# Performance work log

Hardware: AMD Instinct MI355X
Metric: run time of the kernel (lower is better)

## Reference

```python
import math
import jax, jax.numpy as jnp
from jax import lax
import numpy as np

D_MODEL = 1024
BATCH = 4
SEQ = 8192
DEPTH = 2

GRID_W = 64
CTX_LEN = 256
HY_CH = 512
HY_ORDER = 2
HY_EMB = 33
HY_BANDS = (HY_EMB - 1) // 2
HY_FFN = 64
HY_SHORT = 3
HY_DECAY_MIN = math.log(100.0) / 1.5
HY_DECAY_MAX = math.log(100.0) / 0.3
NA_HEADS = 8
NA_HD = 64
NA_WIN_R = 8
NA_WIN_C = 16
NA_QCB = 16
NA_KCB = 32
MLA_HEADS = 8
MLA_Q_RANK = 384
MLA_KV_RANK = 256
MLA_NOPE = 64
MLA_ROPE = 32
MLA_V = 96
ROPE_THETA = 10000.0
Q_BLOCK = 128
FN_CH = 256
FN_GROUPS = 4
FN_GD = FN_CH // FN_GROUPS
D_FF = 4 * D_MODEL
N_EVEN = (DEPTH + 1) // 2
N_ODD = DEPTH // 2
ALPHA = (2.0 * DEPTH) ** 0.25
OUT_SCALE = (8.0 * DEPTH) ** -0.25
LN_EPS = 1e-5


def _norm_stats(x):
    xf = x.astype(jnp.float32)
    mu = jnp.mean(xf, -1, keepdims=True)
    var = jnp.mean(jnp.square(xf - mu), -1, keepdims=True)
    return (xf - mu) * lax.rsqrt(var + LN_EPS)


def _layer_norm(x, g, b):
    return (_norm_stats(x) * g + b).astype(x.dtype)


def _modulate(x, shift, scale):
    return (_norm_stats(x) * (1.0 + scale) + shift).astype(x.dtype)


def _rms_norm(x, g):
    xf = x.astype(jnp.float32)
    y = xf * lax.rsqrt(jnp.mean(jnp.square(xf), -1, keepdims=True) + LN_EPS)
    return (y * g).astype(x.dtype)


def _mlp(h, w1, w2):
    return jnp.square(jax.nn.relu(h @ w1)) @ w2


def _dense_attention(q, k, v, scale):
    s = jnp.einsum('bhqd,bhkd->bhqk', q, k).astype(jnp.float32) * scale
    p = jax.nn.softmax(s, axis=-1).astype(v.dtype)
    return jnp.einsum('bhqk,bhkd->bhqd', p, v)


def _short_conv(u, w):
    L = u.shape[1]
    up = jnp.pad(u, ((0, 0), (1, 1), (0, 0)))
    return up[:, :L] * w[0] + up[:, 1:L + 1] * w[1] + up[:, 2:] * w[2]


def _hyena_filters(L, w1, b1, freq, w2, b2, w3, log_decay):
    pos = jnp.arange(L, dtype=jnp.float32)
    t = pos / max(L - 1, 1)
    w = 2.0 * math.pi * pos / L
    f = jnp.linspace(1e-4, HY_BANDS - 1, HY_BANDS, dtype=jnp.float32)
    ang = w[:, None] * f[None, :]
    z = jnp.concatenate([t[:, None], jnp.cos(ang), -jnp.sin(ang)], -1).astype(w1.dtype)
    hid = jnp.sin(freq * (z @ w1 + b1))
    hid = jnp.sin(freq * (hid @ w2 + b2))
    h = hid @ w3
    decay = jnp.exp(-t[:, None] * jnp.exp(log_decay.astype(jnp.float32)))
    return h * decay.astype(h.dtype)


def _bidir_long_conv(z, h_fwd, h_bwd, skip):
    L = z.shape[1]
    filt = jnp.concatenate([h_fwd, jnp.zeros_like(h_fwd[:1]), h_bwd[:0:-1]], 0)
    zf = jnp.fft.rfft(z.astype(jnp.float32), n=2 * L, axis=1)
    hf = jnp.fft.rfft(filt.astype(jnp.float32), n=2 * L, axis=0)
    y = jnp.fft.irfft(zf * hf[None], n=2 * L, axis=1)[:, :L]
    return (y + z.astype(jnp.float32) * skip.astype(jnp.float32)).astype(z.dtype)


def _hyena(u, conv_w, w1, b1, freq, w2, b2, w3, log_decay, skip):
    L = u.shape[1]
    x1, x2, v = jnp.split(_short_conv(u, conv_w), 3, axis=-1)
    h = _hyena_filters(L, w1, b1, freq, w2, b2, w3, log_decay).reshape(L, HY_ORDER, 2, HY_CH)
    z = x1 * _bidir_long_conv(v, h[:, 0, 0], h[:, 0, 1], skip[0])
    return x2 * _bidir_long_conv(z, h[:, 1, 0], h[:, 1, 1], skip[1])


def _natten(q, k, v, kc, vc, rpb):
    B, L, _ = q.shape
    rows = L // GRID_W
    kr = min(NA_WIN_R, rows)
    shp = (B, rows, GRID_W, NA_HEADS, NA_HD)
    qg, kg, vg = q.reshape(shp), k.reshape(shp), v.reshape(shp)
    ncb = GRID_W // NA_QCB
    qcol = np.arange(GRID_W).reshape(ncb, NA_QCB)
    cs = np.clip(qcol - NA_WIN_C // 2, 0, GRID_W - NA_WIN_C)
    kb = np.clip(np.arange(ncb) * NA_QCB - NA_WIN_C // 2, 0, GRID_W - NA_KCB)
    kcol = kb[:, None] + np.arange(NA_KCB)[None, :]
    col_mask = (kcol[:, None, :] >= cs[..., None]) & (kcol[:, None, :] < cs[..., None] + NA_WIN_C)
    dc_idx = np.clip(kcol[:, None, :] - qcol[..., None] + NA_WIN_C - 1, 0, 2 * NA_WIN_C - 2)
    rpb_c = rpb[:, :, dc_idx]
    scale = NA_HD ** -0.5
    nlat = kr * NA_KCB

    def row_fn(r):
        rs = jnp.clip(r - kr // 2, 0, rows - kr)
        k_blk = lax.dynamic_slice_in_dim(kg, rs, kr, axis=1)[:, :, kcol]
        v_blk = lax.dynamic_slice_in_dim(vg, rs, kr, axis=1)[:, :, kcol]
        q_row = qg[:, r].reshape(B, ncb, NA_QCB, NA_HEADS, NA_HD)
        s_lat = jnp.einsum('bjqhd,brjkhd->bhjqrk', q_row, k_blk).astype(jnp.float32) * scale
        dr = rs + jnp.arange(kr) - r + NA_WIN_R - 1
        bias = jnp.take(rpb_c, dr, axis=1).transpose(0, 2, 3, 1, 4).astype(jnp.float32)
        s_lat = jnp.where(col_mask[:, :, None, :], s_lat + bias, -jnp.inf)
        s_lat = s_lat.reshape(B, NA_HEADS, ncb, NA_QCB, nlat)
        s_ctx = jnp.einsum('bjqhd,bkhd->bhjqk', q_row, kc).astype(jnp.float32) * scale
        p = jax.nn.softmax(jnp.concatenate([s_lat, s_ctx], -1), axis=-1).astype(v.dtype)
        p_lat = p[..., :nlat].reshape(B, NA_HEADS, ncb, NA_QCB, kr, NA_KCB)
        o = jnp.einsum('bhjqrk,brjkhd->bjqhd', p_lat, v_blk) + jnp.einsum('bhjqk,bkhd->bjqhd', p[..., nlat:], vc)
        return o.reshape(B, GRID_W, NA_HEADS * NA_HD)

    out = lax.map(row_fn, jnp.arange(rows))
    return out.transpose(1, 0, 2, 3).reshape(B, L, NA_HEADS * NA_HD)


def _mixer_ab(h, hc, need_ctx, w_in, w_out, conv_w, w1, b1, freq, w2, b2, w3, log_decay, skip, rpb):
    B, L, _ = h.shape
    Lc = hc.shape[1]
    n_hy = 3 * HY_CH
    na_w = NA_HEADS * NA_HD
    hy_args = (conv_w, w1, b1, freq, w2, b2, w3, log_decay, skip)
    u = h @ w_in
    q, k, v = jnp.split(u[..., n_hy:], 3, axis=-1)
    if need_ctx:
        uc = hc @ w_in
        kvc = uc[..., n_hy + na_w:]
    else:
        kvc = hc @ w_in[:, n_hy + na_w:]
    kc, vc = jnp.split(kvc, 2, axis=-1)
    kc = kc.reshape(B, Lc, NA_HEADS, NA_HD)
    vc = vc.reshape(B, Lc, NA_HEADS, NA_HD)
    y_hy = _hyena(u[..., :n_hy], *hy_args)
    y_na = _natten(q, k, v, kc, vc, rpb)
    yl = jnp.concatenate([y_hy, y_na], -1) @ w_out
    if not need_ctx:
        return yl, None
    qc = uc[..., n_hy:n_hy + na_w].reshape(B, Lc, NA_HEADS, NA_HD).transpose(0, 2, 1, 3)
    yc_na = _dense_attention(qc, kc.transpose(0, 2, 1, 3), vc.transpose(0, 2, 1, 3), NA_HD ** -0.5)
    yc_na = yc_na.transpose(0, 2, 1, 3).reshape(B, Lc, na_w)
    yc_hy = _hyena(uc[..., :n_hy], *hy_args)
    yc = jnp.concatenate([yc_hy, yc_na], -1) @ w_out
    return yl, yc


def _axial_rope_tables(L):
    t = jnp.arange(L, dtype=jnp.int32)
    rows = (t // GRID_W).astype(jnp.float32)
    cols = (t % GRID_W).astype(jnp.float32)
    half = MLA_ROPE // 2
    inv = ROPE_THETA ** (-jnp.arange(0, half, 2, dtype=jnp.float32) / half)
    ar = rows[:, None] * inv[None, :]
    ac = cols[:, None] * inv[None, :]
    ang = jnp.concatenate([ar, ar, ac, ac], -1)
    return jnp.cos(ang), jnp.sin(ang)


def _rotate(x, cos, sin):
    qd = MLA_ROPE // 4
    xf = x.astype(jnp.float32)
    a, b, c2, d = xf[..., :qd], xf[..., qd:2 * qd], xf[..., 2 * qd:3 * qd], xf[..., 3 * qd:]
    rot = jnp.concatenate([-b, a, -d, c2], -1)
    return (xf * cos + rot * sin).astype(x.dtype)


def _mla_q(cq, g, w_uq, rope):
    B, L, _ = cq.shape
    q = (_rms_norm(cq, g) @ w_uq).reshape(B, L, MLA_HEADS, MLA_NOPE + MLA_ROPE)
    q_nope, q_pe = q[..., :MLA_NOPE], q[..., MLA_NOPE:]
    if rope is not None:
        q_pe = _rotate(q_pe, *rope)
    return jnp.concatenate([q_nope, q_pe], -1).transpose(0, 2, 1, 3)


def _mla_kv(ckv, kpe, g, w_ukv, rope):
    B, L, _ = ckv.shape
    kv = (_rms_norm(ckv, g) @ w_ukv).reshape(B, L, MLA_HEADS, MLA_NOPE + MLA_V)
    k_nope, v = kv[..., :MLA_NOPE], kv[..., MLA_NOPE:]
    if rope is not None:
        kpe = _rotate(kpe, *rope)
    k_pe = jnp.broadcast_to(kpe[:, :, None, :], (B, L, MLA_HEADS, MLA_ROPE))
    k = jnp.concatenate([k_nope, k_pe], -1)
    return k.transpose(0, 2, 1, 3), v.transpose(0, 2, 1, 3)


def _mla_blocked_attention(q, k, v, kc, vc):
    B, H, L, dq = q.shape
    nb = L // Q_BLOCK
    scale = dq ** -0.5
    qb = q.reshape(B, H, nb, Q_BLOCK, dq).transpose(2, 0, 1, 3, 4)

    def block(qi):
        s = jnp.concatenate([jnp.einsum('bhqd,bhkd->bhqk', qi, k), jnp.einsum('bhqd,bhkd->bhqk', qi, kc)], -1)
        p = jax.nn.softmax(s.astype(jnp.float32) * scale, axis=-1).astype(v.dtype)
        return jnp.einsum('bhqk,bhkd->bhqd', p[..., :L], v) + jnp.einsum('bhqk,bhkd->bhqd', p[..., L:], vc)

    o = lax.map(block, qb)
    return o.transpose(1, 0, 3, 2, 4).reshape(B, L, H * MLA_V)


def _fnet(u, g, b):
    B, L, _ = u.shape
    ug = _layer_norm(u.reshape(B, L, FN_GROUPS, FN_GD), g.reshape(FN_GROUPS, FN_GD), b.reshape(FN_GROUPS, FN_GD))
    y = jnp.fft.fft2(ug.astype(jnp.float32), axes=(1, 3), norm='ortho').real
    return y.astype(u.dtype).reshape(B, L, FN_CH)


def _mixer_cd(h, hc, need_ctx, w_in, w_out, q_norm, w_uq, kv_norm, w_ukv, fn_g, fn_b):
    B, L, _ = h.shape
    Lc = hc.shape[1]
    o_kv = MLA_Q_RANK
    o_pe = o_kv + MLA_KV_RANK
    o_fn = o_pe + MLA_ROPE
    cos, sin = _axial_rope_tables(L)
    u = h @ w_in
    q = _mla_q(u[..., :o_kv], q_norm, w_uq, (cos[:, None, :], sin[:, None, :]))
    k, v = _mla_kv(u[..., o_kv:o_pe], u[..., o_pe:o_fn], kv_norm, w_ukv, (cos, sin))
    kvc = hc @ w_in[:, o_kv:o_fn]
    kc, vc = _mla_kv(kvc[..., :MLA_KV_RANK], kvc[..., MLA_KV_RANK:], kv_norm, w_ukv, None)
# ... rest of the reference not shown
```

## Files before the change

### kernel.hip

```cpp
#include <hip/hip_runtime.h>
#include <hip/hip_cooperative_groups.h>
#include <cstdio>
namespace cg = cooperative_groups;

#define DI __device__ __forceinline__
typedef unsigned short u16;
typedef unsigned int u32;
using bf16x8 = __attribute__((ext_vector_type(8))) short;
using f32x4 = __attribute__((ext_vector_type(4))) float;
using f32x16 = __attribute__((ext_vector_type(16))) float;
using U4 = __attribute__((ext_vector_type(4))) unsigned int;
using U2 = __attribute__((ext_vector_type(2))) unsigned int;
using F4 = __attribute__((ext_vector_type(4))) float;
#define mk4(a, b, c, d) (U4{(u32)(a), (u32)(b), (u32)(c), (u32)(d)})
#define mk2(a, b) (U2{(u32)(a), (u32)(b)})
#define mkf4(a, b, c, d) (F4{(a), (b), (c), (d)})

constexpr int NB = 4, SEQL = 8192, LC = 256;
constexpr int NLAT = NB * SEQL;
constexpr int NCTX = NB * LC;
constexpr int R = NLAT + NCTX;
constexpr int LT = SEQL + LC;
constexpr float ALPHA = 1.4142135623730951f;
constexpr float LN_EPS = 1e-5f;
constexpr float LOG2E = 1.4426950408889634f;

constexpr size_t O_WT_ABIN = 0;
constexpr size_t O_WT_ABOUT = O_WT_ABIN + 3072ull * 1024 * 2;
constexpr size_t O_WT_W1 = O_WT_ABOUT + 1024ull * 1024 * 2;
constexpr size_t O_WT_W2 = O_WT_W1 + 2ull * 4096 * 1024 * 2;
constexpr size_t O_WT_CDIN = O_WT_W2 + 2ull * 4096 * 1024 * 2;
constexpr size_t O_WT_CDOUT = O_WT_CDIN + 1024ull * 1024 * 2;
constexpr size_t O_WT_UQ = O_WT_CDOUT + 1024ull * 1024 * 2;
constexpr size_t O_WT_UKV = O_WT_UQ + 768ull * 384 * 2;
constexpr size_t O_MOD = O_WT_UKV + 1280ull * 256 * 2;
constexpr size_t O_TCTX = O_MOD + 2ull * 5 * 6144 * 4;
constexpr size_t O_S = (O_TCTX + 2ull * 512 * 512 * 2 + 255) & ~(size_t)255;
constexpr size_t O_D = O_S + (size_t)R * 1024 * 4;
constexpr size_t O_HBUF = O_D;
constexpr size_t O_UQK = O_D + (size_t)R * 1024 * 2;
constexpr size_t O_VT0 = O_UQK + (size_t)R * 1024 * 2;
constexpr size_t O_UHYT = O_VT0 + 4ull * 512 * LT * 2;
constexpr size_t O_TLAT = O_UHYT + 4ull * 1536 * LT * 2;
constexpr size_t O_ZT = O_D;
constexpr size_t O_YNA = O_D + 4ull * 512 * LT * 2;
constexpr size_t O_YHYT = O_UQK;
constexpr size_t O_A1 = O_UQK;
constexpr size_t O_U1 = O_UQK;
constexpr size_t O_Q = O_U1 + (size_t)R * 1024 * 2;
constexpr size_t O_KB = O_Q + (size_t)NLAT * 768 * 2;
constexpr size_t O_VT1 = O_KB + 32ull * LT * 96 * 2;
constexpr size_t O_XT = O_VT1 + 32ull * LT * 96 * 2;
constexpr size_t O_Y1 = O_D;
constexpr size_t WS_NEED = O_A1 + (size_t)R * 4096 * 2;
static_assert(WS_NEED <= 536870912ull, "ws too large");
static_assert(O_TLAT + 2ull * 512 * 16384 * 2 <= WS_NEED, "l0 region");
static_assert(O_XT + 1024ull * 16384 * 2 <= WS_NEED, "l1 region");

constexpr int SMEM_BYTES = 73728 + 1024;

struct Params {
  const float *x, *c, *ctx, *c_ctx, *mod_w, *mod_b, *ln_g, *ln_b, *mlp_w1, *mlp_w2, *ab_w_in, *ab_w_out, *hy_conv_w,
      *hy_w1, *hy_b1, *hy_freq, *hy_w2, *hy_b2, *hy_w3, *hy_log_decay, *hy_skip, *na_rpb, *cd_w_in, *cd_w_out,
      *mla_q_norm, *mla_w_uq, *mla_kv_norm, *mla_w_ukv, *fn_g, *fn_b;
  float* out;
  char* ws;
};

DI int tidx() { int t = __builtin_amdgcn_workitem_id_x(); asm volatile("" : "+v"(t)); return t; }
DI int bidx() { int b = __builtin_amdgcn_workgroup_id_x(); asm volatile("" : "+s"(b)); return b; }
DI char* wsp(const Params& p) { char* w = p.ws; asm volatile("" : "+s"(w)); return w; }

DI u16 f2bf(float x) {
  u32 u = __float_as_uint(x);
  u += 0x7fffu + ((u >> 16) & 1u);
  return (u16)(u >> 16);
}
DI float bf2f(u16 h) { return __uint_as_float(((u32)h) << 16); }
DI u32 pack2(float a, float b) { return (u32)f2bf(a) | ((u32)f2bf(b) << 16); }
DI float wave_sum(float v) {
#pragma unroll
  for (int o = 32; o >= 1; o >>= 1) v += __shfl_xor(v, o);
  return v;
}
DI f32x4 mfma16(bf16x8 a, bf16x8 b, f32x4 c) { return __builtin_amdgcn_mfma_f32_16x16x32_bf16(a, b, c, 0, 0, 0); }
DI f32x16 mfma32(bf16x8 a, bf16x8 b, f32x16 c) { return __builtin_amdgcn_mfma_f32_32x32x16_bf16(a, b, c, 0, 0, 0); }

DI const float* modp(const Params& p, int l, int bidx) { return (const float*)(wsp(p) + O_MOD) + ((size_t)l * 5 + bidx) * 6144; }
DI int bidx_of(int m) { return m < NLAT ? (m >> 13) : 4; }
DI void bs_of(int m, int& b, int& s) {
  if (m < NLAT) { b = m >> 13; s = m & 8191; }
  else { int t = m - NLAT; b = t >> 8; s = SEQL + (t & 255); }
}

constexpr int BK = 64, LROW = BK + 8;
constexpr int STAGE_U16 = 2 * 128 * LROW;

struct ALoadRow {
  const u16* A; int lda; U4 r0, r1, r2, r3;
  DI void fetch(int m0, int k0, int tid) {
    const u16* base = A + (size_t)(m0 + (tid >> 3)) * lda + k0 + (tid & 7) * 8;
    r0 = *(const U4*)(base);
    r1 = *(const U4*)(base + (size_t)32 * lda);
    r2 = *(const U4*)(base + (size_t)64 * lda);
    r3 = *(const U4*)(base + (size_t)96 * lda);
  }
  DI void commit(u16* sA, int tid) {
    u16* d = sA + (tid >> 3) * LROW + (tid & 7) * 8;
    *(U4*)(d) = r0; *(U4*)(d + 32 * LROW) = r1; *(U4*)(d + 64 * LROW) = r2; *(U4*)(d + 96 * LROW) = r3;
  }
};

// ... 48 lines not shown
    return mk4(pack2(v0, v1), pack2(v2, v3), pack2(v4, v5), pack2(v6, v7));
  }
  int k_, kk_;
  DI void fetch(int m0, int k0, int tid) { k_ = m0 + (tid >> 3); kk_ = k0 + (tid & 7) * 8; }
  DI void commit(u16* sA, int tid) {
    u16* d = sA + (tid >> 3) * LROW + (tid & 7) * 8;
    __builtin_amdgcn_sched_barrier(0);
    *(U4*)(d) = gen(k_, kk_);
    __builtin_amdgcn_sched_barrier(0);
    *(U4*)(d + 32 * LROW) = gen(k_ + 32, kk_);
    __builtin_amdgcn_sched_barrier(0);
    *(U4*)(d + 64 * LROW) = gen(k_ + 64, kk_);
    __builtin_amdgcn_sched_barrier(0);
    *(U4*)(d + 96 * LROW) = gen(k_ + 96, kk_);
    __builtin_amdgcn_sched_barrier(0);
  }
};

struct BLoadRow {
  const u16* B; int ldb; U4 r0, r1, r2, r3;
  DI void fetch(int n0, int k0, int tid) {
    const u16* base = B + (size_t)(n0 + (tid >> 3)) * ldb + k0 + (tid & 7) * 8;
    r0 = *(const U4*)(base);
    r1 = *(const U4*)(base + (size_t)32 * ldb);
    r2 = *(const U4*)(base + (size_t)64 * ldb);
    r3 = *(const U4*)(base + (size_t)96 * ldb);
  }
  DI void commit(u16* sB, int tid) {
    u16* d = sB + (tid >> 3) * LROW + (tid & 7) * 8;
    *(U4*)(d) = r0; *(U4*)(d + 32 * LROW) = r1; *(U4*)(d + 64 * LROW) = r2; *(U4*)(d + 96 * LROW) = r3;
  }
};

template <class AL, class EP>
DI void gemm_tile(AL& al, const u16* __restrict__ Bt, int ldb, int K, int m0, int n0, EP& ep, char* smem) {
  const int tid = tidx(), lane = tid & 63, w = tid >> 6, wm = w >> 1, wn = w & 1, r16 = lane & 15, g = lane >> 4;
  u16* sbase = (u16*)smem;
  f32x4 acc[4][4];
#pragma unroll
  for (int i = 0; i < 4; ++i)
#pragma unroll
    for (int j = 0; j < 4; ++j) acc[i][j] = f32x4{0.f, 0.f, 0.f, 0.f};
  BLoadRow bl; bl.B = Bt; bl.ldb = ldb;
  al.fetch(m0, 0, tid);
  bl.fetch(n0, 0, tid);
  __syncthreads();
  al.commit(sbase, tid);
  bl.commit(sbase + 128 * LROW, tid);
  __syncthreads();
  const int nk = K / BK;
  for (int kt = 0; kt < nk; ++kt) {
    u16* sA = sbase + (kt & 1) * STAGE_U16;
    u16* sB = sA + 128 * LROW;
    if (kt + 1 < nk) { al.fetch(m0, (kt + 1) * BK, tid); bl.fetch(n0, (kt + 1) * BK, tid); }
#pragma unroll
    for (int ks = 0; ks < 2; ++ks) {
      bf16x8 a[4], b[4];
#pragma unroll
      for (int i = 0; i < 4; ++i) a[i] = *(const bf16x8*)(sA + (wm * 64 + i * 16 + r16) * LROW + ks * 32 + g * 8);
#pragma unroll
      for (int j = 0; j < 4; ++j) b[j] = *(const bf16x8*)(sB + (wn * 64 + j * 16 + r16) * LROW + ks * 32 + g * 8);
#pragma unroll
      for (int i = 0; i < 4; ++i)
#pragma unroll
        for (int j = 0; j < 4; ++j) acc[i][j] = mfma16(a[i], b[j], acc[i][j]);
    }
    if (kt + 1 < nk) {
      u16* nA = sbase + ((kt + 1) & 1) * STAGE_U16;
      al.commit(nA, tid);
      bl.commit(nA + 128 * LROW, tid);
    }
    __syncthreads();
  }
#pragma unroll
  for (int i = 0; i < 4; ++i)
#pragma unroll
    for (int j = 0; j < 4; ++j) ep.apply(m0 + wm * 64 + i * 16 + g * 4, n0 + wn * 64 + j * 16 + r16, acc[i][j]);
}

struct EpWin0 {
  u16 *uhyT, *uqk, *vT;
  DI void apply(int mb, int n, f32x4 v) {
    int b, s; bs_of(mb, b, s);
    if (n < 1536) {
      U2 o = mk2(pack2(v[0], v[1]), pack2(v[2], v[3]));
      *(U2*)(uhyT + ((size_t)(b * 1536 + n)) * LT + s) = o;
    } else if (n < 2560) {
#pragma unroll
      for (int r = 0; r < 4; ++r) uqk[(size_t)(mb + r) * 1024 + (n - 1536)] = f2bf(v[r]);
    } else {
      U2 o = mk2(pack2(v[0], v[1]), pack2(v[2], v[3]));
      *(U2*)(vT + ((size_t)(b * 512 + (n - 2560))) * LT + s) = o;
    }
  }
};
struct EpResid {
  const float* xlat; const float* xctx; float* S; const float* mod; int goff;
  DI void apply(int mb, int n, f32x4 v) {
    float gt = mod[(size_t)bidx_of(mb) * 6144 + goff + n];
#pragma unroll
    for (int r = 0; r < 4; ++r) {
      int m = mb + r;
      float xi = (m < NLAT) ? xlat[(size_t)m * 1024 + n] : xctx[(size_t)(m - NLAT) * 1024 + n];
      S[(size_t)m * 1024 + n] = ALPHA * xi + gt * v[r];
    }
  }
};
struct EpRelu2 {
  u16* a1;
  DI void apply(int mb, int n, f32x4 v) {
#pragma unroll
    for (int r = 0; r < 4; ++r) { float t = fmaxf(v[r], 0.f); a1[(size_t)(mb + r) * 4096 + n] = f2bf(t * t); }
  }
};
struct EpPlain {
  u16* dst; int ld;
  DI void apply(int mb, int n, f32x4 v) {
#pragma unroll
    for (int r = 0; r < 4; ++r) dst[(size_t)(mb + r) * ld + n] = f2bf(v[r]);
  }
};
struct EpQ {
  u16* q; const float* srow; int m0;
  DI void apply(int mb, int n, f32x4 v) {
    int hc = n % 96;
    float val[4], par[4];
#pragma unroll
    for (int r = 0; r < 4; ++r) { val[r] = v[r] * srow[mb - m0 + r]; par[r] = __shfl_xor(val[r], 8); }
    if (hc >= 64) {
      int i = hc - 64, axis = i >> 4, second = (i >> 3) & 1, idx = i & 7;
      float inv = exp2f(-(float)idx * (13.287712379549449f / 8.f));
#pragma unroll
      for (int r = 0; r < 4; ++r) {
        int s = (mb + r) & 8191;
        float pos = (float)(axis ? (s & 63) : (s >> 6));
        float sn, cs; sincosf(pos * inv, &sn, &cs);
        val[r] = second ? (val[r] * cs + par[r] * sn) : (val[r] * cs - par[r] * sn);
      }
    }
    const float qs = 0.10206207261596575f * LOG2E;
#pragma unroll
    for (int r = 0; r < 4; ++r) q[(size_t)(mb + r) * 768 + n] = f2bf(val[r] * qs);
  }
};
struct EpKV {
  u16 *kb, *vT; const float* srow; int m0;
  DI void apply(int mb, int n, f32x4 v) {
    int hh = n / 160, cc = n % 160;
    int b, s; bs_of(mb, b, s);
    float val[4];
#pragma unroll
    for (int r = 0; r < 4; ++r) val[r] = v[r] * srow[mb - m0 + r];
    if (cc < 64) {
#pragma unroll
      for (int r = 0; r < 4; ++r) kb[((size_t)(b * 8 + hh) * LT + s + r) * 96 + cc] = f2bf(val[r]);
    } else {
      U2 o = mk2(pack2(val[0], val[1]), pack2(val[2], val[3]));
      *(U2*)(vT + ((size_t)((b * 8 + hh) * 96 + (cc - 64))) * LT + s) = o;
    }
  }
};
struct EpFnet {
  u16* y1;
  DI void apply(int mb, int n, f32x4 v) {
    int b = n >> 8, ch = n & 255;
    const float sc = 0.0013810679320049757f;
#pragma unroll
    for (int r = 0; r < 4; ++r) y1[((size_t)(b * 8192 + mb + r)) * 1024 + 768 + ch] = f2bf(v[r] * sc);
  }
};

DI void rms_rows(const u16* A, int lda, int K, int m0, float* srow) {
  int tid = tidx(), row = tid >> 1, half = tid & 1;
  const u16* a = A + (size_t)(m0 + row) * lda + half * (K / 2);
  float ss = 0.f;
  for (int k = 0; k < K / 2; k += 8) {
    U4 q = *(const U4*)(a + k);
    u32 w[4] = {q.x, q.y, q.z, q.w};
#pragma unroll
    for (int e = 0; e < 4; ++e) { float lo = __uint_as_float(w[e] << 16), hi = __uint_as_float(w[e] & 0xffff0000u); ss += lo * lo + hi * hi; }
  }
  ss += __shfl_xor(ss, 1);
  if (half == 0) srow[row] = rsqrtf(ss / (float)K + LN_EPS);
}

DI void tr_tile(const float* src, int K, int N, int Nvalid, u16* dst, const float* gk, int tile, char* smem) {
  float* t = (float*)smem;
  int ntn = N / 64, kt = tile / ntn, nt = tile % ntn, k0 = kt * 64, n0 = nt * 64, tid = tidx();
#pragma unroll
  for (int ps = 0; ps < 4; ++ps) {
    int i = ps * 16 + (tid >> 4), j = (tid & 15) * 4;
    F4 v = mkf4(0.f, 0.f, 0.f, 0.f);
    if (n0 + j < Nvalid) v = *(const F4*)(src + (size_t)(k0 + i) * Nvalid + n0 + j);
    float sc = gk ? gk[k0 + i] : 1.f;
    t[i * 65 + j] = v.x * sc; t[i * 65 + j + 1] = v.y * sc; t[i * 65 + j + 2] = v.z * sc; t[i * 65 + j + 3] = v.w * sc;
  }
// ... 518 lines not shown
        O[d] = mfma32(__builtin_bit_cast(bf16x8, q), pf[kk], O[d]);
      }
    }
    if (kt + 1 < NKT) MLA_COMMIT(sb + ((kt + 1) & 1) * MLA_STAGE);
    __syncthreads();
  }
  float l = lrun + __shfl_xor(lrun, 32);
  float inv = 1.f / l;
#pragma unroll
  for (int d = 0; d < 3; ++d)
#pragma unroll
    for (int i4 = 0; i4 < 4; ++i4) {
      int dd = 32 * d + 8 * i4 + 4 * h2;
      U2 o = mk2(pack2(O[d][4 * i4] * inv, O[d][4 * i4 + 1] * inv), pack2(O[d][4 * i4 + 2] * inv, O[d][4 * i4 + 3] * inv));
      *(U2*)(Y1 + (size_t)qrow * 1024 + h * 96 + dd) = o;
    }
}

DI void kpe_item(const Params& p, int it) {
  const int tid = tidx();
  const u16* u1 = (const u16*)(wsp(p) + O_U1);
  u16* kbuf = (u16*)(wsp(p) + O_KB);
#pragma unroll
  for (int ps = 0; ps < 8; ++ps) {
    int m = it * 64 + ps * 8 + (tid >> 5), i = tid & 31;
    float v = bf2f(u1[(size_t)m * 1024 + 640 + i]);
    float pr = bf2f(u1[(size_t)m * 1024 + 640 + (i ^ 8)]);
    int b, s; bs_of(m, b, s);
    float o = v;
    if (m < NLAT) {
      int axis = i >> 4, second = (i >> 3) & 1, idx = i & 7;
      float inv = exp2f(-(float)idx * (13.287712379549449f / 8.f));
      float pos = (float)(axis ? (s & 63) : (s >> 6));
      float sn, cs; sincosf(pos * inv, &sn, &cs);
      o = second ? (v * cs + pr * sn) : (v * cs - pr * sn);
    }
    u16 ob = f2bf(o);
#pragma unroll
    for (int hh = 0; hh < 8; ++hh) kbuf[((size_t)(b * 8 + hh) * LT + s) * 96 + 64 + i] = ob;
  }
}

DI void fnet1_item(const Params& p, char* smem, int it) {
  const int tid = tidx();
  float* xs = (float*)smem;
  float* ct = xs + 64 * 257;
  float* st = ct + 64;
  const u16* u1 = (const u16*)(wsp(p) + O_U1);
  u16* XT = (u16*)(wsp(p) + O_XT);
  const int m0 = it * 64;
  if (tid < 64) { float sn, cs; sincosf(6.283185307179586f * (float)tid / 64.f, &sn, &cs); ct[tid] = cs; st[tid] = sn; }
  for (int e = tid; e < 64 * 256; e += 256) {
    int tok = e >> 8, ch = e & 255;
    xs[tok * 257 + ch] = bf2f(u1[(size_t)(m0 + tok) * 1024 + 672 + ch]);
  }
  __syncthreads();
  const int tok = tid & 63, gq = tid >> 6;
  float xr[64];
  {
    float* xp = xs + tok * 257 + gq * 64;
    float s = 0.f;
#pragma unroll
    for (int jj = 0; jj < 64; ++jj) { xr[jj] = xp[jj]; s += xr[jj]; }
    float mu = s * (1.f / 64.f), q2 = 0.f;
#pragma unroll
    for (int jj = 0; jj < 64; ++jj) { float d = xr[jj] - mu; q2 += d * d; }
    float rstd = rsqrtf(q2 * (1.f / 64.f) + LN_EPS);
#pragma unroll
    for (int jj = 0; jj < 64; ++jj) xr[jj] = (xr[jj] - mu) * rstd * p.fn_g[gq * 64 + jj] + p.fn_b[gq * 64 + jj];
  }
  const int b = m0 >> 13, t = (m0 & 8191) + tok;
  for (int mm = 0; mm < 64; ++mm) {
    float c = 0.f, s = 0.f;
#pragma unroll
    for (int jj = 0; jj < 64; ++jj) { int idx = (mm * jj) & 63; c += xr[jj] * ct[idx]; s += xr[jj] * st[idx]; }
    size_t n = (size_t)(b * 256 + gq * 64 + mm);
    XT[n * 16384 + t] = f2bf(c);
    XT[n * 16384 + 8192 + t] = f2bf(s);
  }
}

#ifndef STAGE_LIMIT
#define STAGE_LIMIT 99
#endif

__global__ void __launch_bounds__(256, 2) mega(Params p) {
  cg::grid_group grid = cg::this_grid();
  __shared__ __attribute__((aligned(16))) char smem[SMEM_BYTES];
  char* ws = wsp(p);
  const int nblk = gridDim.x, bid = bidx();
  float* S = (float*)(ws + O_S);
  u16* hbuf = (u16*)(ws + O_HBUF);

  phase_prep(p, smem);
  grid.sync();
  phase_ln<true, false, true>(p, R, nullptr, nullptr, nullptr, false, 0, 0, 1024);
  grid.sync();

  for (int l = 0; l < 2; ++l) {
    const int rows = (l == 0) ? R : NLAT;
    const float* mod = modp(p, l, 0);
    if (l == 0) {
      {
        ALoadRow al; al.A = hbuf; al.lda = 1024;
        EpWin0 ep; ep.uhyT = (u16*)(ws + O_UHYT); ep.uqk = (u16*)(ws + O_UQK); ep.vT = (u16*)(ws + O_VT0);
        const int ntile = (R / 128) * 24;
        for (int t = bid; t < ntile; t += nblk) gemm_tile(al, (const u16*)(ws + O_WT_ABIN), 1024, 1024, (t / 24) * 128, (t % 24) * 128, ep, smem);
      }
      grid.sync();
      {
        const int n_toep = 1024, n_na = 4096, n_nac = 128, n_tc = 512;
        for (int it = bid; it < n_toep + n_na + n_nac + n_tc; it += nblk) {
          __syncthreads();
          int t = it;
          if (t < n_toep) { toep_item(p, smem, 0, t >> 1, t & 1); continue; }
          t -= n_toep;
          u16* Pw = (u16*)smem + (tidx() >> 6) * (16 * 520);
          if (t < n_na) { int b = t >> 10, r = (t >> 3) & 127, h = t & 7; natten_wave(p, Pw, b, h, true, r, tidx() >> 6, 0); continue; }
          t -= n_na;
          if (t < n_nac) { int b = t >> 5, h = (t >> 2) & 7, q4 = t & 3; natten_wave(p, Pw, b, h, false, 0, 0, q4 * 4 + (tidx() >> 6)); continue; }
          t -= n_nac;
          toep_ctx_item(p, smem, 0, t);
        }
      }
      grid.sync();
      {
        for (int it = bid; it < 1024 + 512; it += nblk) {
          __syncthreads();
          if (it < 1024) toep_item(p, smem, 1, it >> 1, it & 1);
          else toep_ctx_item(p, smem, 1, it - 1024);
        }
      }
      grid.sync();
      {
        ALoadMix al; al.YT = (const u16*)(ws + O_YHYT); al.YN = (const u16*)(ws + O_YNA);
        EpResid ep; ep.xlat = p.x; ep.xctx = p.ctx; ep.S = S; ep.mod = mod; ep.goff = 2048;
        const int ntile = (R / 128) * 8;
        for (int t = bid; t < ntile; t += nblk) gemm_tile(al, (const u16*)(ws + O_WT_ABOUT), 1024, 1024, (t / 8) * 128, (t % 8) * 128, ep, smem);
      }
      grid.sync();
    } else {
      {
        ALoadRow al; al.A = hbuf; al.lda = 1024;
        EpPlain ep; ep.dst = (u16*)(ws + O_U1); ep.ld = 1024;
        const int ntile = (R / 128) * 8;
        for (int t = bid; t < ntile; t += nblk) gemm_tile(al, (const u16*)(ws + O_WT_CDIN), 1024, 1024, (t / 8) * 128, (t % 8) * 128, ep, smem);
      }
      grid.sync();
      {
        const int n_q = (NLAT / 128) * 6, n_kv = (R / 128) * 10, n_kpe = R / 64, n_f1 = NLAT / 64;
        float* srow = (float*)(smem + 73728);
        const u16* u1 = (const u16*)(ws + O_U1);
        for (int it = bid; it < n_q + n_kv + n_kpe + n_f1; it += nblk) {
          __syncthreads();
          int t = it;
          if (t < n_q) {
            int m0 = (t / 6) * 128, n0 = (t % 6) * 128;
            rms_rows(u1, 1024, 384, m0, srow);
            ALoadRow al; al.A = u1; al.lda = 1024;
            EpQ ep; ep.q = (u16*)(ws + O_Q); ep.srow = srow; ep.m0 = m0;
            gemm_tile(al, (const u16*)(ws + O_WT_UQ), 384, 384, m0, n0, ep, smem);
            continue;
          }
          t -= n_q;
          if (t < n_kv) {
            int m0 = (t / 10) * 128, n0 = (t % 10) * 128;
            rms_rows(u1 + 384, 1024, 256, m0, srow);
            ALoadRow al; al.A = u1 + 384; al.lda = 1024;
            EpKV ep; ep.kb = (u16*)(ws + O_KB); ep.vT = (u16*)(ws + O_VT1); ep.srow = srow; ep.m0 = m0;
            gemm_tile(al, (const u16*)(ws + O_WT_UKV), 256, 256, m0, n0, ep, smem);
            continue;
          }
          t -= n_kv;
          if (t < n_kpe) { kpe_item(p, t); continue; }
          t -= n_kpe;
          fnet1_item(p, smem, t);
        }
      }
      grid.sync();
      {
        const int n_mla = 2048, n_fn = 512;
        for (int it = bid; it < n_mla + n_fn; it += nblk) {
          __syncthreads();
          if (it < n_mla) { int b = it >> 9, h = (it >> 6) & 7, qb = it & 63; mla_item(p, smem, b, h, qb); continue; }
          int t = it - n_mla;
          ALoadDFT al;
          EpFnet ep; ep.y1 = (u16*)(ws + O_Y1);
          gemm_tile(al, (const u16*)(ws + O_XT), 16384, 16384, (t >> 3) * 128, (t & 7) * 128, ep, smem);
        }
      }
      grid.sync();
      {
        ALoadRow al; al.A = (const u16*)(ws + O_Y1); al.lda = 1024;
        EpResid ep; ep.xlat = S; ep.xctx = S + (size_t)NLAT * 1024; ep.S = S; ep.mod = mod; ep.goff = 2048;
        const int ntile = (NLAT / 128) * 8;
        for (int t = bid; t < ntile; t += nblk) gemm_tile(al, (const u16*)(ws + O_WT_CDOUT), 1024, 1024, (t / 8) * 128, (t % 8) * 128, ep, smem);
      }
      grid.sync();
    }
    phase_ln<false, true, true>(p, rows, p.ln_g + (size_t)(l * 2 + 0) * 1024, p.ln_b + (size_t)(l * 2 + 0) * 1024, nullptr, true, l, 3072, 4096);
    grid.sync();
    {
      ALoadRow al; al.A = hbuf; al.lda = 1024;
      EpRelu2 ep; ep.a1 = (u16*)(ws + O_A1);
      const int ntile = (rows / 128) * 32;
      const u16* W = (const u16*)(ws + O_WT_W1) + (size_t)l * 4096 * 1024;
      for (int t = bid; t < ntile; t += nblk) gemm_tile(al, W, 1024, 1024, (t / 32) * 128, (t % 32) * 128, ep, smem);
    }
    grid.sync();
    {
      ALoadRow al; al.A = (const u16*)(ws + O_A1); al.lda = 4096;
      EpResid ep; ep.xlat = S; ep.xctx = S + (size_t)NLAT * 1024; ep.S = S; ep.mod = mod; ep.goff = 5120;
      const int ntile = (rows / 128) * 8;
      const u16* W = (const u16*)(ws + O_WT_W2) + (size_t)l * 4096 * 1024;
      for (int t = bid; t < ntile; t += nblk) gemm_tile(al, W, 4096, 4096, (t / 8) * 128, (t % 8) * 128, ep, smem);
    }
    grid.sync();
    if (l == 0) phase_ln<false, true, true>(p, R, p.ln_g + 1024, p.ln_b + 1024, nullptr, true, 1, 0, 1024);
    else phase_ln<false, true, false>(p, NLAT, p.ln_g + 3 * 1024, p.ln_b + 3 * 1024, p.out, false, 0, 0, 0);
    if (l == 0) grid.sync();
  }
}

extern "C" void kernel_launch(void* const* d_in, const int* in_sizes, int n_in, void* d_out, int out_size, void* d_ws,
                              size_t ws_size, hipStream_t stream) {
  static int grid_blocks = 0;
  if (!grid_blocks) {
    int dev = 0, cus = 0, per_cu = 0;
    hipGetDevice(&dev);
    hipDeviceGetAttribute(&cus, hipDeviceAttributeMultiprocessorCount, dev);
    hipOccupancyMaxActiveBlocksPerMultiprocessor(&per_cu, mega, 256, 0);
    if (per_cu > 2) per_cu = 2;
    if (per_cu < 1) per_cu = 1;
    grid_blocks = cus * per_cu;
  }
  Params p{};
  const float** f = (const float**)&p;
  for (int i = 0; i < 30; ++i) f[i] = (const float*)d_in[i];
  p.out = (float*)d_out;
  p.ws = (char*)d_ws;
  void* args[] = {&p};
  hipError_t e = hipLaunchCooperativeKernel((void*)mega, dim3(grid_blocks), dim3(256), args, 0, stream);
  if (e != hipSuccess) fprintf(stderr, "cooperative launch failed: %s (grid %d)\n", hipGetErrorString(e), grid_blocks);
}
```

Baseline: 8.651 ms.

## Add swapped-operand MFMA epilogues, two-register prefetch, hardware bf16 pack, custom grid barrier

Several unrelated changes land together. The GEMM tile now keeps two register sets of prefetched global loads so fetches run two K-steps ahead. A SWAP template variant exchanges the MFMA operands so each lane holds four consecutive output columns, which lets most epilogues write vectorized 64-bit or 128-bit stores instead of scalar ones. Separately, bf16 packing now uses the v_cvt_pk_bf16_f32 instruction, sincosf is replaced by the hardware sin/cos builtins, and cooperative grid.sync is replaced by a hand-written atomic counter barrier that is reset with a memset before each launch. The extra prefetch registers may reduce occupancy, and the fast sin/cos lose some precision. REP_* debug macros are added but default to 1.

Result: faster. 7.742 ms (-10.5%).

```diff
diff --git a/kernel.hip b/kernel.hip
--- a/kernel.hip
+++ b/kernel.hip
@@ -53,7 +53,8 @@
 constexpr size_t O_XT = O_VT1 + 32ull * LT * 96 * 2;
 constexpr size_t O_Y1 = O_D;
 constexpr size_t WS_NEED = O_A1 + (size_t)R * 4096 * 2;
-static_assert(WS_NEED <= 536870912ull, "ws too large");
+constexpr size_t O_BAR = (WS_NEED + 255) & ~(size_t)255;
+static_assert(O_BAR + 256 <= 536870912ull, "ws too large");
 static_assert(O_TLAT + 2ull * 512 * 16384 * 2 <= WS_NEED, "l0 region");
 static_assert(O_XT + 1024ull * 16384 * 2 <= WS_NEED, "l1 region");
 
@@ -71,13 +72,9 @@
 DI int bidx() { int b = __builtin_amdgcn_workgroup_id_x(); asm volatile("" : "+s"(b)); return b; }
 DI char* wsp(const Params& p) { char* w = p.ws; asm volatile("" : "+s"(w)); return w; }
 
-DI u16 f2bf(float x) {
-  u32 u = __float_as_uint(x);
-  u += 0x7fffu + ((u >> 16) & 1u);
-  return (u16)(u >> 16);
-}
+DI u32 pack2(float a, float b) { u32 r; asm("v_cvt_pk_bf16_f32 %0, %1, %2" : "=v"(r) : "v"(a), "v"(b)); return r; }
+DI u16 f2bf(float x) { return (u16)pack2(x, 0.f); }
 DI float bf2f(u16 h) { return __uint_as_float(((u32)h) << 16); }
-DI u32 pack2(float a, float b) { return (u32)f2bf(a) | ((u32)f2bf(b) << 16); }
 DI float wave_sum(float v) {
 #pragma unroll
   for (int o = 32; o >= 1; o >>= 1) v += __shfl_xor(v, o);
@@ -192,8 +189,27 @@
   }
 };
 
-template <class AL, class EP>
-DI void gemm_tile(AL& al, const u16* __restrict__ Bt, int ldb, int K, int m0, int n0, EP& ep, char* smem) {
+template <bool SWAP>
+DI void gemm_compute(f32x4 (&acc)[4][4], const u16* sA, const u16* sB, int wm, int wn, int r16, int g) {
+#pragma unroll
+  for (int ks = 0; ks < 2; ++ks) {
+    bf16x8 a[4], b[4];
+#pragma unroll
+    for (int i = 0; i < 4; ++i) a[i] = *(const bf16x8*)(sA + (wm * 64 + i * 16 + r16) * LROW + ks * 32 + g * 8);
+#pragma unroll
+    for (int j = 0; j < 4; ++j) b[j] = *(const bf16x8*)(sB + (wn * 64 + j * 16 + r16) * LROW + ks * 32 + g * 8);
+#pragma unroll
+    for (int i = 0; i < 4; ++i)
+#pragma unroll
+      for (int j = 0; j < 4; ++j) {
+        if (SWAP) acc[i][j] = mfma16(b[j], a[i], acc[i][j]);
+        else acc[i][j] = mfma16(a[i], b[j], acc[i][j]);
+      }
+  }
+}
+
+template <bool SWAP, class AL, class EP>
+DI void gemm_tile(AL& al0, const u16* __restrict__ Bt, int ldb, int K, int m0, int n0, EP& ep, char* smem) {
   const int tid = tidx(), lane = tid & 63, w = tid >> 6, wm = w >> 1, wn = w & 1, r16 = lane & 15, g = lane >> 4;
   u16* sbase = (u16*)smem;
   f32x4 acc[4][4];
@@ -201,45 +217,38 @@
   for (int i = 0; i < 4; ++i)
 #pragma unroll
     for (int j = 0; j < 4; ++j) acc[i][j] = f32x4{0.f, 0.f, 0.f, 0.f};
-  BLoadRow bl; bl.B = Bt; bl.ldb = ldb;
-  al.fetch(m0, 0, tid);
-  bl.fetch(n0, 0, tid);
-  __syncthreads();
-  al.commit(sbase, tid);
-  bl.commit(sbase + 128 * LROW, tid);
-  __syncthreads();
+  AL al1 = al0;
+  BLoadRow bl0, bl1; bl0.B = Bt; bl0.ldb = ldb; bl1.B = Bt; bl1.ldb = ldb;
   const int nk = K / BK;
-  for (int kt = 0; kt < nk; ++kt) {
-    u16* sA = sbase + (kt & 1) * STAGE_U16;
-    u16* sB = sA + 128 * LROW;
-    if (kt + 1 < nk) { al.fetch(m0, (kt + 1) * BK, tid); bl.fetch(n0, (kt + 1) * BK, tid); }
-#pragma unroll
-    for (int ks = 0; ks < 2; ++ks) {
-      bf16x8 a[4], b[4];
-#pragma unroll
-      for (int i = 0; i < 4; ++i) a[i] = *(const bf16x8*)(sA + (wm * 64 + i * 16 + r16) * LROW + ks * 32 + g * 8);
-#pragma unroll
-      for (int j = 0; j < 4; ++j) b[j] = *(const bf16x8*)(sB + (wn * 64 + j * 16 + r16) * LROW + ks * 32 + g * 8);
-#pragma unroll
-      for (int i = 0; i < 4; ++i)
-#pragma unroll
-        for (int j = 0; j < 4; ++j) acc[i][j] = mfma16(a[i], b[j], acc[i][j]);
-    }
-    if (kt + 1 < nk) {
-      u16* nA = sbase + ((kt + 1) & 1) * STAGE_U16;
-      al.commit(nA, tid);
-      bl.commit(nA + 128 * LROW, tid);
-    }
+  al0.fetch(m0, 0, tid); bl0.fetch(n0, 0, tid);
+  al1.fetch(m0, BK, tid); bl1.fetch(n0, BK, tid);
+  __syncthreads();
+  al0.commit(sbase, tid); bl0.commit(sbase + 128 * LROW, tid);
+  __syncthreads();
+  u16* const sA0 = sbase; u16* const sB0 = sbase + 128 * LROW;
+  u16* const sA1 = sbase + STAGE_U16; u16* const sB1 = sA1 + 128 * LROW;
+  for (int kt = 0; kt < nk; kt += 2) {
+    if (kt + 2 < nk) { al0.fetch(m0, (kt + 2) * BK, tid); bl0.fetch(n0, (kt + 2) * BK, tid); }
+    gemm_compute<SWAP>(acc, sA0, sB0, wm, wn, r16, g);
+    al1.commit(sA1, tid); bl1.commit(sB1, tid);
     __syncthreads();
+    if (kt + 3 < nk) { al1.fetch(m0, (kt + 3) * BK, tid); bl1.fetch(n0, (kt + 3) * BK, tid); }
+    gemm_compute<SWAP>(acc, sA1, sB1, wm, wn, r16, g);
+    if (kt + 2 < nk) { al0.commit(sA0, tid); bl0.commit(sB0, tid); }
+    __syncthreads();
   }
 #pragma unroll
   for (int i = 0; i < 4; ++i)
 #pragma unroll
-    for (int j = 0; j < 4; ++j) ep.apply(m0 + wm * 64 + i * 16 + g * 4, n0 + wn * 64 + j * 16 + r16, acc[i][j]);
+    for (int j = 0; j < 4; ++j) {
+      if (SWAP) ep.apply_t(m0 + wm * 64 + i * 16 + r16, n0 + wn * 64 + j * 16 + g * 4, acc[i][j]);
+      else ep.apply(m0 + wm * 64 + i * 16 + g * 4, n0 + wn * 64 + j * 16 + r16, acc[i][j]);
+    }
 }
 
 struct EpWin0 {
   u16 *uhyT, *uqk, *vT;
+  DI void apply_t(int m, int nb, f32x4 v) { *(U2*)(uqk + (size_t)m * 1024 + (nb - 1536)) = mk2(pack2(v[0], v[1]), pack2(v[2], v[3])); }
   DI void apply(int mb, int n, f32x4 v) {
     int b, s; bs_of(mb, b, s);
     if (n < 1536) {
@@ -256,6 +265,12 @@
 };
 struct EpResid {
   const float* xlat; const float* xctx; float* S; const float* mod; int goff;
+  DI void apply_t(int m, int nb, f32x4 v) {
+    F4 gt = *(const F4*)(mod + (size_t)bidx_of(m) * 6144 + goff + nb);
+    const float* xp = (m < NLAT) ? xlat + (size_t)m * 1024 + nb : xctx + (size_t)(m - NLAT) * 1024 + nb;
+    F4 xi = *(const F4*)xp;
+    *(F4*)(S + (size_t)m * 1024 + nb) = mkf4(ALPHA * xi.x + gt.x * v[0], ALPHA * xi.y + gt.y * v[1], ALPHA * xi.z + gt.z * v[2], ALPHA * xi.w + gt.w * v[3]);
+  }
   DI void apply(int mb, int n, f32x4 v) {
     float gt = mod[(size_t)bidx_of(mb) * 6144 + goff + n];
 #pragma unroll
@@ -268,6 +283,10 @@
 };
 struct EpRelu2 {
   u16* a1;
+  DI void apply_t(int m, int nb, f32x4 v) {
+    float t0 = fmaxf(v[0], 0.f), t1 = fmaxf(v[1], 0.f), t2 = fmaxf(v[2], 0.f), t3 = fmaxf(v[3], 0.f);
+    *(U2*)(a1 + (size_t)m * 4096 + nb) = mk2(pack2(t0 * t0, t1 * t1), pack2(t2 * t2, t3 * t3));
+  }
   DI void apply(int mb, int n, f32x4 v) {
 #pragma unroll
     for (int r = 0; r < 4; ++r) { float t = fmaxf(v[r], 0.f); a1[(size_t)(mb + r) * 4096 + n] = f2bf(t * t); }
@@ -275,6 +294,7 @@
 };
 struct EpPlain {
   u16* dst; int ld;
+  DI void apply_t(int m, int nb, f32x4 v) { *(U2*)(dst + (size_t)m * ld + nb) = mk2(pack2(v[0], v[1]), pack2(v[2], v[3])); }
   DI void apply(int mb, int n, f32x4 v) {
 #pragma unroll
     for (int r = 0; r < 4; ++r) dst[(size_t)(mb + r) * ld + n] = f2bf(v[r]);
@@ -282,6 +302,27 @@
 };
 struct EpQ {
   u16* q; const float* srow; int m0;
+  DI void apply_t(int m, int nb, f32x4 v) {
+    int hc = nb % 96;
+    float sr = srow[m - m0];
+    float val[4], par[4];
+#pragma unroll
+    for (int r = 0; r < 4; ++r) { val[r] = v[r] * sr; par[r] = __shfl_xor(val[r], 32); }
+    if (hc >= 64) {
+      int i0 = hc - 64, axis = i0 >> 4, second = (i0 >> 3) & 1;
+      int s = m & 8191;
+      float pos = (float)(axis ? (s & 63) : (s >> 6));
+#pragma unroll
+      for (int r = 0; r < 4; ++r) {
+        int idx = (i0 + r) & 7;
+        float inv = exp2f(-(float)idx * (13.287712379549449f / 8.f));
+        float rv = pos * inv * 0.15915494309189535f; float sn = __builtin_amdgcn_sinf(rv), cs = __builtin_amdgcn_cosf(rv);
+        val[r] = second ? (val[r] * cs + par[r] * sn) : (val[r] * cs - par[r] * sn);
+      }
+    }
+    const float qs = 0.10206207261596575f * LOG2E;
+    *(U2*)(q + (size_t)m * 768 + nb) = mk2(pack2(val[0] * qs, val[1] * qs), pack2(val[2] * qs, val[3] * qs));
+  }
   DI void apply(int mb, int n, f32x4 v) {
     int hc = n % 96;
     float val[4], par[4];
@@ -294,7 +335,7 @@
       for (int r = 0; r < 4; ++r) {
         int s = (mb + r) & 8191;
         float pos = (float)(axis ? (s & 63) : (s >> 6));
-        float sn, cs; sincosf(pos * inv, &sn, &cs);
+        float rv = pos * inv * 0.15915494309189535f; float sn = __builtin_amdgcn_sinf(rv), cs = __builtin_amdgcn_cosf(rv);
         val[r] = second ? (val[r] * cs + par[r] * sn) : (val[r] * cs - par[r] * sn);
       }
     }
@@ -305,6 +346,7 @@
 };
 struct EpKV {
   u16 *kb, *vT; const float* srow; int m0;
+  DI void apply_t(int, int, f32x4) {}
   DI void apply(int mb, int n, f32x4 v) {
     int hh = n / 160, cc = n % 160;
     int b, s; bs_of(mb, b, s);
@@ -322,6 +364,11 @@
 };
 struct EpFnet {
   u16* y1;
+  DI void apply_t(int m, int nb, f32x4 v) {
+    int b = nb >> 8, ch = nb & 255;
+    const float sc = 0.0013810679320049757f;
+    *(U2*)(y1 + ((size_t)(b * 8192 + m)) * 1024 + 768 + ch) = mk2(pack2(v[0] * sc, v[1] * sc), pack2(v[2] * sc, v[3] * sc));
+  }
   DI void apply(int mb, int n, f32x4 v) {
     int b = n >> 8, ch = n & 255;
     const float sc = 0.0013810679320049757f;
@@ -906,7 +953,7 @@
       int axis = i >> 4, second = (i >> 3) & 1, idx = i & 7;
       float inv = exp2f(-(float)idx * (13.287712379549449f / 8.f));
       float pos = (float)(axis ? (s & 63) : (s >> 6));
-      float sn, cs; sincosf(pos * inv, &sn, &cs);
+      float rv = pos * inv * 0.15915494309189535f; float sn = __builtin_amdgcn_sinf(rv), cs = __builtin_amdgcn_cosf(rv);
       o = second ? (v * cs + pr * sn) : (v * cs - pr * sn);
     }
     u16 ob = f2bf(o);
@@ -923,7 +970,7 @@
   const u16* u1 = (const u16*)(wsp(p) + O_U1);
   u16* XT = (u16*)(wsp(p) + O_XT);
   const int m0 = it * 64;
-  if (tid < 64) { float sn, cs; sincosf(6.283185307179586f * (float)tid / 64.f, &sn, &cs); ct[tid] = cs; st[tid] = sn; }
+  if (tid < 64) { float sn = __builtin_amdgcn_sinf((float)tid / 64.f), cs = __builtin_amdgcn_cosf((float)tid / 64.f); ct[tid] = cs; st[tid] = sn; }
   for (int e = tid; e < 64 * 256; e += 256) {
     int tok = e >> 8, ch = e & 255;
     xs[tok * 257 + ch] = bf2f(u1[(size_t)(m0 + tok) * 1024 + 672 + ch]);
@@ -954,8 +1001,39 @@
   }
 }
 
-#ifndef STAGE_LIMIT
-#define STAGE_LIMIT 99
+DI void gbar(unsigned* ctr, unsigned& target, unsigned nblk) {
+  asm volatile("s_waitcnt vmcnt(0)" ::: "memory");
+  __syncthreads();
+  target += nblk;
+  if (__builtin_amdgcn_workitem_id_x() == 0) {
+    __builtin_amdgcn_s_waitcnt(0);
+    __builtin_amdgcn_fence(__ATOMIC_RELEASE, "agent");
+    asm volatile("s_waitcnt vmcnt(0)" ::: "memory");
+    __hip_atomic_fetch_add(ctr, 1u, __ATOMIC_RELAXED, __HIP_MEMORY_SCOPE_AGENT);
+    while (__hip_atomic_load(ctr, __ATOMIC_RELAXED, __HIP_MEMORY_SCOPE_AGENT) < target) __builtin_amdgcn_s_sleep(1);
+    __builtin_amdgcn_fence(__ATOMIC_ACQUIRE, "agent");
+    asm volatile("s_waitcnt vmcnt(0)" ::: "memory");
+  }
+  __syncthreads();
+}
+
+#ifndef REP_MLA
+#define REP_MLA 1
+#endif
+#ifndef REP_TOEP
+#define REP_TOEP 1
+#endif
+#ifndef REP_MLP1
+#define REP_MLP1 1
+#endif
+#ifndef REP_NAT
+#define REP_NAT 1
+#endif
+#ifndef REP_FNG
+#define REP_FNG 1
+#endif
+#ifndef REP_WIN
+#define REP_WIN 1
 #endif
 
 __global__ void __launch_bounds__(256, 2) mega(Params p) {
@@ -965,11 +1043,14 @@
   const int nblk = gridDim.x, bid = bidx();
   float* S = (float*)(ws + O_S);
   u16* hbuf = (u16*)(ws + O_HBUF);
+  unsigned* barp = (unsigned*)(ws + O_BAR);
+  unsigned bar_target = 0;
+#define SYNC() gbar(barp, bar_target, (unsigned)nblk)
 
   phase_prep(p, smem);
   grid.sync();
   phase_ln<true, false, true>(p, R, nullptr, nullptr, nullptr, false, 0, 0, 1024);
-  grid.sync();
+  SYNC();
 
   for (int l = 0; l < 2; ++l) {
     const int rows = (l == 0) ? R : NLAT;
@@ -979,48 +1060,52 @@
         ALoadRow al; al.A = hbuf; al.lda = 1024;
         EpWin0 ep; ep.uhyT = (u16*)(ws + O_UHYT); ep.uqk = (u16*)(ws + O_UQK); ep.vT = (u16*)(ws + O_VT0);
         const int ntile = (R / 128) * 24;
-        for (int t = bid; t < ntile; t += nblk) gemm_tile(al, (const u16*)(ws + O_WT_ABIN), 1024, 1024, (t / 24) * 128, (t % 24) * 128, ep, smem);
-      }
-      grid.sync();
+        for (int rep = 0; rep < REP_WIN; ++rep) for (int t = bid; t < ntile; t += nblk) {
+          int nt = t % 24;
+          if (nt >= 12 && nt < 20) gemm_tile<true>(al, (const u16*)(ws + O_WT_ABIN), 1024, 1024, (t / 24) * 128, nt * 128, ep, smem);
+          else gemm_tile<false>(al, (const u16*)(ws + O_WT_ABIN), 1024, 1024, (t / 24) * 128, nt * 128, ep, smem);
+        }
+      }
+      SYNC();
       {
         const int n_toep = 1024, n_na = 4096, n_nac = 128, n_tc = 512;
         for (int it = bid; it < n_toep + n_na + n_nac + n_tc; it += nblk) {
           __syncthreads();
           int t = it;
-          if (t < n_toep) { toep_item(p, smem, 0, t >> 1, t & 1); continue; }
+          if (t < n_toep) { for (int rep = 0; rep < REP_TOEP; ++rep) { __syncthreads(); toep_item(p, smem, 0, t >> 1, t & 1); } continue; }
           t -= n_toep;
           u16* Pw = (u16*)smem + (tidx() >> 6) * (16 * 520);
-          if (t < n_na) { int b = t >> 10, r = (t >> 3) & 127, h = t & 7; natten_wave(p, Pw, b, h, true, r, tidx() >> 6, 0); continue; }
+          if (t < n_na) { int b = t >> 10, r = (t >> 3) & 127, h = t & 7; for (int rep = 0; rep < REP_NAT; ++rep) { __syncthreads(); natten_wave(p, Pw, b, h, true, r, tidx() >> 6, 0); } continue; }
           t -= n_na;
           if (t < n_nac) { int b = t >> 5, h = (t >> 2) & 7, q4 = t & 3; natten_wave(p, Pw, b, h, false, 0, 0, q4 * 4 + (tidx() >> 6)); continue; }
           t -= n_nac;
           toep_ctx_item(p, smem, 0, t);
         }
       }
-      grid.sync();
+      SYNC();
       {
         for (int it = bid; it < 1024 + 512; it += nblk) {
           __syncthreads();
-          if (it < 1024) toep_item(p, smem, 1, it >> 1, it & 1);
+          if (it < 1024) { for (int rep = 0; rep < REP_TOEP; ++rep) { __syncthreads(); toep_item(p, smem, 1, it >> 1, it & 1); } }
           else toep_ctx_item(p, smem, 1, it - 1024);
         }
       }
-      grid.sync();
+      SYNC();
       {
         ALoadMix al; al.YT = (const u16*)(ws + O_YHYT); al.YN = (const u16*)(ws + O_YNA);
         EpResid ep; ep.xlat = p.x; ep.xctx = p.ctx; ep.S = S; ep.mod = mod; ep.goff = 2048;
         const int ntile = (R / 128) * 8;
-        for (int t = bid; t < ntile; t += nblk) gemm_tile(al, (const u16*)(ws + O_WT_ABOUT), 1024, 1024, (t / 8) * 128, (t % 8) * 128, ep, smem);
-      }
-      grid.sync();
+        for (int t = bid; t < ntile; t += nblk) gemm_tile<true>(al, (const u16*)(ws + O_WT_ABOUT), 1024, 1024, (t / 8) * 128, (t % 8) * 128, ep, smem);
+      }
+      SYNC();
     } else {
       {
         ALoadRow al; al.A = hbuf; al.lda = 1024;
         EpPlain ep; ep.dst = (u16*)(ws + O_U1); ep.ld = 1024;
         const int ntile = (R / 128) * 8;
-        for (int t = bid; t < ntile; t += nblk) gemm_tile(al, (const u16*)(ws + O_WT_CDIN), 1024, 1024, (t / 8) * 128, (t % 8) * 128, ep, smem);
-      }
-      grid.sync();
+        for (int t = bid; t < ntile; t += nblk) gemm_tile<true>(al, (const u16*)(ws + O_WT_CDIN), 1024, 1024, (t / 8) * 128, (t % 8) * 128, ep, smem);
+      }
+      SYNC();
       {
         const int n_q = (NLAT / 128) * 6, n_kv = (R / 128) * 10, n_kpe = R / 64, n_f1 = NLAT / 64;
         float* srow = (float*)(smem + 73728);
@@ -1033,7 +1118,7 @@
             rms_rows(u1, 1024, 384, m0, srow);
             ALoadRow al; al.A = u1; al.lda = 1024;
             EpQ ep; ep.q = (u16*)(ws + O_Q); ep.srow = srow; ep.m0 = m0;
-            gemm_tile(al, (const u16*)(ws + O_WT_UQ), 384, 384, m0, n0, ep, smem);
+            gemm_tile<true>(al, (const u16*)(ws + O_WT_UQ), 384, 384, m0, n0, ep, smem);
             continue;
           }
           t -= n_q;
@@ -1042,7 +1127,7 @@
             rms_rows(u1 + 384, 1024, 256, m0, srow);
             ALoadRow al; al.A = u1 + 384; al.lda = 1024;
             EpKV ep; ep.kb = (u16*)(ws + O_KB); ep.vT = (u16*)(ws + O_VT1); ep.srow = srow; ep.m0 = m0;
-            gemm_tile(al, (const u16*)(ws + O_WT_UKV), 256, 256, m0, n0, ep, smem);
+            gemm_tile<false>(al, (const u16*)(ws + O_WT_UKV), 256, 256, m0, n0, ep, smem);
             continue;
           }
           t -= n_kv;
@@ -1051,48 +1136,48 @@
           fnet1_item(p, smem, t);
         }
       }
-      grid.sync();
+      SYNC();
       {
         const int n_mla = 2048, n_fn = 512;
         for (int it = bid; it < n_mla + n_fn; it += nblk) {
           __syncthreads();
-          if (it < n_mla) { int b = it >> 9, h = (it >> 6) & 7, qb = it & 63; mla_item(p, smem, b, h, qb); continue; }
+          if (it < n_mla) { int b = it >> 9, h = (it >> 6) & 7, qb = it & 63; for (int rep = 0; rep < REP_MLA; ++rep) { __syncthreads(); mla_item(p, smem, b, h, qb); } continue; }
           int t = it - n_mla;
           ALoadDFT al;
           EpFnet ep; ep.y1 = (u16*)(ws + O_Y1);
-          gemm_tile(al, (const u16*)(ws + O_XT), 16384, 16384, (t >> 3) * 128, (t & 7) * 128, ep, smem);
+          for (int rep = 0; rep < REP_FNG; ++rep) gemm_tile<true>(al, (const u16*)(ws + O_XT), 16384, 16384, (t >> 3) * 128, (t & 7) * 128, ep, smem);
         }
       }
-      grid.sync();
+      SYNC();
       {
         ALoadRow al; al.A = (const u16*)(ws + O_Y1); al.lda = 1024;
         EpResid ep; ep.xlat = S; ep.xctx = S + (size_t)NLAT * 1024; ep.S = S; ep.mod = mod; ep.goff = 2048;
         const int ntile = (NLAT / 128) * 8;
-        for (int t = bid; t < ntile; t += nblk) gemm_tile(al, (const u16*)(ws + O_WT_CDOUT), 1024, 1024, (t / 8) * 128, (t % 8) * 128, ep, smem);
-      }
-      grid.sync();
+        for (int t = bid; t < ntile; t += nblk) gemm_tile<true>(al, (const u16*)(ws + O_WT_CDOUT), 1024, 1024, (t / 8) * 128, (t % 8) * 128, ep, smem);
+      }
+      SYNC();
     }
     phase_ln<false, true, true>(p, rows, p.ln_g + (size_t)(l * 2 + 0) * 1024, p.ln_b + (size_t)(l * 2 + 0) * 1024, nullptr, true, l, 3072, 4096);
-    grid.sync();
+    SYNC();
     {
       ALoadRow al; al.A = hbuf; al.lda = 1024;
       EpRelu2 ep; ep.a1 = (u16*)(ws + O_A1);
       const int ntile = (rows / 128) * 32;
       const u16* W = (const u16*)(ws + O_WT_W1) + (size_t)l * 4096 * 1024;
-      for (int t = bid; t < ntile; t += nblk) gemm_tile(al, W, 1024, 1024, (t / 32) * 128, (t % 32) * 128, ep, smem);
-    }
-    grid.sync();
+      for (int rep = 0; rep < REP_MLP1; ++rep) for (int t = bid; t < ntile; t += nblk) gemm_tile<true>(al, W, 1024, 1024, (t / 32) * 128, (t % 32) * 128, ep, smem);
+    }
+    SYNC();
     {
       ALoadRow al; al.A = (const u16*)(ws + O_A1); al.lda = 4096;
       EpResid ep; ep.xlat = S; ep.xctx = S + (size_t)NLAT * 1024; ep.S = S; ep.mod = mod; ep.goff = 5120;
       const int ntile = (rows / 128) * 8;
       const u16* W = (const u16*)(ws + O_WT_W2) + (size_t)l * 4096 * 1024;
-      for (int t = bid; t < ntile; t += nblk) gemm_tile(al, W, 4096, 4096, (t / 8) * 128, (t % 8) * 128, ep, smem);
-    }
-    grid.sync();
+      for (int t = bid; t < ntile; t += nblk) gemm_tile<true>(al, W, 4096, 4096, (t / 8) * 128, (t % 8) * 128, ep, smem);
+    }
+    SYNC();
     if (l == 0) phase_ln<false, true, true>(p, R, p.ln_g + 1024, p.ln_b + 1024, nullptr, true, 1, 0, 1024);
     else phase_ln<false, true, false>(p, NLAT, p.ln_g + 3 * 1024, p.ln_b + 3 * 1024, p.out, false, 0, 0, 0);
-    if (l == 0) grid.sync();
+    if (l == 0) SYNC();
   }
 }
 
@@ -1113,6 +1198,7 @@
   for (int i = 0; i < 30; ++i) f[i] = (const float*)d_in[i];
   p.out = (float*)d_out;
   p.ws = (char*)d_ws;
+  hipMemsetAsync((char*)d_ws + O_BAR, 0, 256, stream);
   void* args[] = {&p};
   hipError_t e = hipLaunchCooperativeKernel((void*)mega, dim3(grid_blocks), dim3(256), args, 0, stream);
   if (e != hipSuccess) fprintf(stderr, "cooperative launch failed: %s (grid %d)\n", hipGetErrorString(e), grid_blocks);
```
